# Performance work log

Hardware: AMD Instinct MI355X
Metric: run time of the kernel (lower is better)

The kernel has to match this reference:

```python
"""Hybrid decoder residual block: Griffin-style parallel branches with sigmoid gates.

Inputs:  x (BATCH, SEQ, D_MODEL) float32 plus per-layer parameters stacked on a
leading DEPTH axis.  Output: (BATCH, SEQ, D_MODEL).

Per layer (sandwich RMSNorm around each sub-layer):
  u   = RMSNorm_pre(x)
  one combined input projection u @ w_in -> [q | k | v | ssm_in | gate_attn | gate_ssm]
  branch A: causal differential attention (NoPE), 8 heads, each with two 64-d
            softmax maps; (p1 - lambda p2) @ v, per-head RMSNorm, * (1 - lambda_init)
  branch B: S5 diagonal complex SSM, 64 groups of 16 channels, each group drives
            one 64-d complex state (ZOH, associative scan), y = Re(C s) + D u,
            then GELU + half-GLU
  merge:    m = sig(g_a) * (yA @ Wa) + sig(g_s) * (yB @ Ws);  mix = m @ w_out
  x   = x + RMSNorm_post(mix)
  x   = x + RMSNorm_post(SwiGLU(RMSNorm_pre(x)))
"""
import math
import jax, jax.numpy as jnp
from jax import lax
import numpy as np

D_MODEL = 2048
BATCH = 4
SEQ = 8192
DEPTH = 1

ATTN_WIDTH = D_MODEL // 2
HEAD_DIM = 64
N_DIFF_HEADS = ATTN_WIDTH // (2 * HEAD_DIM)
SSM_WIDTH = D_MODEL // 2
SSM_GROUP = 16
N_SSM_GROUPS = SSM_WIDTH // SSM_GROUP
SSM_STATE = 64
D_FF = -(-8 * D_MODEL // (3 * 256)) * 256
IN_COLS = 3 * ATTN_WIDTH + SSM_WIDTH + 2 * D_MODEL
Q_BLOCK = 128
EPS = 1e-6
DT_MIN = 1e-3
DT_MAX = 1e-1
NEG_INF = -1e30


def _rms_norm(x, w):
    xf = x.astype(jnp.float32)
    y = xf * lax.rsqrt(jnp.mean(xf * xf, axis=-1, keepdims=True) + EPS)
    return (y * w.astype(jnp.float32)).astype(x.dtype)


def _lambda_init(layer_idx):
    return 0.8 - 0.6 * math.exp(-0.3 * layer_idx)


def _diff_attention(q, k, v, lam, lam_init, subln_w):
    bsz, seq, n_heads, _, dh = q.shape
    e = v.shape[-1]
    scale = dh ** -0.5
    n_blocks = seq // Q_BLOCK
    kpos = jnp.arange(seq)

    def one_block(i):
        start = i * Q_BLOCK
        qb = lax.dynamic_slice_in_dim(q, start, Q_BLOCK, axis=1)
        s = jnp.einsum('bqhcd,bkhcd->bhcqk', qb, k).astype(jnp.float32) * scale
        qpos = start + jnp.arange(Q_BLOCK)
        causal = kpos[None, :] <= qpos[:, None]
        s = jnp.where(causal, s, NEG_INF)
        p = jax.nn.softmax(s, axis=-1)
        a = p[:, :, 0] - lam * p[:, :, 1]
        return jnp.einsum('bhqk,bkhe->bqhe', a.astype(v.dtype), v)

    o = lax.map(one_block, jnp.arange(n_blocks))
    o = jnp.moveaxis(o, 0, 1).reshape(bsz, seq, n_heads, e)
    o = _rms_norm(o, subln_w) * (1.0 - lam_init)
    return o.reshape(bsz, seq, n_heads * e)


def _ssm_binop(left, right):
    a1, b1 = left
    a2, b2 = right
    return a1 * a2, a2 * b1 + b2


def _s5_groups(u, a_re, a_im, log_dt, b_re, b_im, c_re, c_im, d_skip):
    f32 = jnp.float32
    lam = lax.complex(a_re.astype(f32), a_im.astype(f32))
    dt = jnp.exp(log_dt.astype(f32))[:, None]
    a_bar = jnp.exp(lam * dt)
    b = lax.complex(b_re.astype(f32), b_im.astype(f32))
    b_bar = ((a_bar - 1.0) / lam)[..., None] * b
    c = lax.complex(c_re.astype(f32), c_im.astype(f32))
    d = d_skip.astype(f32)

    def one_sequence(u_seq):
        uf = u_seq.astype(f32)
        bu = jnp.einsum('gph,lgh->lgp', b_bar, uf.astype(jnp.complex64))
        a_seq = jnp.broadcast_to(a_bar, bu.shape)
        _, states = lax.associative_scan(_ssm_binop, (a_seq, bu), axis=0)
        y = jnp.einsum('ghp,lgp->lgh', c, states).real + d * uf
        return y.astype(u_seq.dtype)

    return lax.map(one_sequence, u)


def setup_inputs(seed: int = 0) -> dict:
    key = jax.random.key(seed)
    ks = jax.random.split(key, 32)
    f32 = jnp.float32

    def nrm(k, shape, scale):
        return jax.random.normal(k, shape, f32) * scale

    def gain(k, shape):
        return 1.0 + 0.01 * jax.random.normal(k, shape, f32)

    L_, G, P, H = DEPTH, N_SSM_GROUPS, SSM_STATE, SSM_GROUP
    x = jax.random.normal(ks[0], (BATCH, SEQ, D_MODEL), f32)
    a_re = -0.5 + 0.01 * jax.random.normal(ks[1], (L_, G, P), f32)
    a_im = math.pi * jnp.arange(P, dtype=f32)[None, None, :] + 0.01 * jax.random.normal(ks[2], (L_, G, P), f32)
    log_dt = jax.random.uniform(ks[3], (L_, G), f32, math.log(DT_MIN), math.log(DT_MAX))
    return {
        "x": x,
        "w_in": nrm(ks[4], (L_, D_MODEL, IN_COLS), D_MODEL ** -0.5),
        "lambda_q1": nrm(ks[5], (L_, HEAD_DIM), 0.1),
        "lambda_k1": nrm(ks[6], (L_, HEAD_DIM), 0.1),
        "lambda_q2": nrm(ks[7], (L_, HEAD_DIM), 0.1),
        "lambda_k2": nrm(ks[8], (L_, HEAD_DIM), 0.1),
        "subln_w": gain(ks[9], (L_, 2 * HEAD_DIM)),
        "ssm_a_re": a_re,
        "ssm_a_im": a_im,
        "ssm_log_dt": log_dt,
        "ssm_b_re": nrm(ks[10], (L_, G, P, H), (2 * H) ** -0.5),
        "ssm_b_im": nrm(ks[11], (L_, G, P, H), (2 * H) ** -0.5),
        "ssm_c_re": nrm(ks[12], (L_, G, H, P), P ** -0.5),
        "ssm_c_im": nrm(ks[13], (L_, G, H, P), P ** -0.5),
        "ssm_d": nrm(ks[14], (L_, G, H), 1.0),
        "w_glu": nrm(ks[15], (L_, SSM_WIDTH, SSM_WIDTH), SSM_WIDTH ** -0.5),
        "b_glu": nrm(ks[16], (L_, SSM_WIDTH), 0.01),
        "w_attn_branch": nrm(ks[17], (L_, ATTN_WIDTH, D_MODEL), ATTN_WIDTH ** -0.5),
        "w_ssm_branch": nrm(ks[18], (L_, SSM_WIDTH, D_MODEL), SSM_WIDTH ** -0.5),
        "w_out": nrm(ks[19], (L_, D_MODEL, D_MODEL), D_MODEL ** -0.5),
        "norm_mix_pre": gain(ks[20], (L_, D_MODEL)),
        "norm_mix_post": gain(ks[21], (L_, D_MODEL)),
        "w_ffn_gate": nrm(ks[22], (L_, D_MODEL, D_FF), D_MODEL ** -0.5),
        "w_ffn_up": nrm(ks[23], (L_, D_MODEL, D_FF), D_MODEL ** -0.5),
        "w_ffn_down": nrm(ks[24], (L_, D_FF, D_MODEL), D_FF ** -0.5),
        "norm_ffn_pre": gain(ks[25], (L_, D_MODEL)),
        "norm_ffn_post": gain(ks[26], (L_, D_MODEL)),
    }


def reference(x, w_in, lambda_q1, lambda_k1, lambda_q2, lambda_k2, subln_w,
              ssm_a_re, ssm_a_im, ssm_log_dt, ssm_b_re, ssm_b_im, ssm_c_re, ssm_c_im,
              ssm_d, w_glu, b_glu, w_attn_branch, w_ssm_branch, w_out,
              norm_mix_pre, norm_mix_post, w_ffn_gate, w_ffn_up, w_ffn_down,
              norm_ffn_pre, norm_ffn_post):
    bsz, seq, _ = x.shape
    splits = np.cumsum([ATTN_WIDTH, ATTN_WIDTH, ATTN_WIDTH, SSM_WIDTH, D_MODEL]).tolist()
    h = x
    for l in range(DEPTH):
        lam_init = _lambda_init(l)
        u = _rms_norm(h, norm_mix_pre[l])
        proj = u @ w_in[l]
        q, k, v, s_in, g_a, g_s = jnp.split(proj, splits, axis=-1)
        q = q.reshape(bsz, seq, N_DIFF_HEADS, 2, HEAD_DIM)
        k = k.reshape(bsz, seq, N_DIFF_HEADS, 2, HEAD_DIM)
        v = v.reshape(bsz, seq, N_DIFF_HEADS, 2 * HEAD_DIM)
        f32 = jnp.float32
        lam = (jnp.exp(jnp.sum(lambda_q1[l].astype(f32) * lambda_k1[l].astype(f32)))
               - jnp.exp(jnp.sum(lambda_q2[l].astype(f32) * lambda_k2[l].astype(f32)))
               + lam_init)
        y_a = _diff_attention(q, k, v, lam, lam_init, subln_w[l])

        s_u = s_in.reshape(bsz, seq, N_SSM_GROUPS, SSM_GROUP)
        y_s = _s5_groups(s_u, ssm_a_re[l], ssm_a_im[l], ssm_log_dt[l], ssm_b_re[l],
                         ssm_b_im[l], ssm_c_re[l], ssm_c_im[l], ssm_d[l])
        y_s = jax.nn.gelu(y_s.reshape(bsz, seq, SSM_WIDTH))
        y_s = y_s * jax.nn.sigmoid(y_s @ w_glu[l] + b_glu[l])

        merged = (jax.nn.sigmoid(g_a) * (y_a @ w_attn_branch[l])
                  + jax.nn.sigmoid(g_s) * (y_s @ w_ssm_branch[l]))
        h = h + _rms_norm(merged @ w_out[l], norm_mix_post[l])
        z = _rms_norm(h, norm_ffn_pre[l])
        f = (jax.nn.silu(z @ w_ffn_gate[l]) * (z @ w_ffn_up[l])) @ w_ffn_down[l]
        h = h + _rms_norm(f, norm_ffn_post[l])
    return h
```

## Files before the change

kernel.hip:

```cpp
#include <hip/hip_runtime.h>
#include <cstdio>
#include <cstdint>
constexpr size_t AWS_Q = 256ull << 20, AWS_K = 320ull << 20, AWS_V = 384ull << 20, AWS_OLO = 768ull << 20, AWS_OHI = 832ull << 20, AWS_YA = 128ull << 20, AWS_SW = 768 * 1024;
__device__ __forceinline__ int tid_now() { int t = threadIdx.x; asm volatile("" : "+v"(t)); return t; }
namespace pg8 {
#define PG8_LAS __attribute__((address_space(3)))
typedef unsigned short bf16_t;
typedef short bf16x8 __attribute__((ext_vector_type(8)));
typedef float f32x4 __attribute__((ext_vector_type(4)));
typedef unsigned u32x4 __attribute__((ext_vector_type(4)));
constexpr int BM = 256, BK = 64, HALF = 128, HTB = HALF * BK * 2  , STAGE_BYTES = 8 * HTB, NXCD = 8, WGM = 8;

__host__ __device__ __forceinline__ int lds_byte(int r, int c) { const int st = (r >> 4) * 2 + (c >> 5), rr = r & 15, cc = c & 31, ob = rr * 64 + cc * 2; return st * 1024 + (ob ^ (((ob >> 9) & 1) << 5)); }
__host__ __device__ __forceinline__ void stage_rc(int b, int& R, int& C) { const int st = b / 1024, sb = b % 1024, swz = sb ^ (((sb >> 9) & 1) << 5); R = (st >> 1) * 16 + swz / 64; C = (st & 1) * 32 + (swz % 64) / 2; }
__host__ __device__ __forceinline__ int perm32(int rho) { const int n = rho >> 4, i = rho & 15; return 8 * (i >> 2) + 4 * n + (i & 3); }

struct Unit { int pm, pn; };
struct Gemm { const bf16_t* A; const bf16_t* Bt; int M, N, K; int t8 = 0; };

struct StaticOrder {
    int nM, nN, nwg, G, c;
    __host__ __device__ void init(int M, int N, int G_, int c_) { nM = M / BM; nN = N / BM; nwg = nM * nN; G = G_; c = c_; }
    __host__ __device__ bool next(int i, Unit& u) const {
        const long L = (long)i * G + c; if (L >= nwg) return false;
// ... 569 lines not shown
#pragma unroll
                for (int bj = 0; bj < 2; ++bj) { const size_t o = ro + bj * HALF, ox = rx + bj * HALF; pg8::f32x4 v0 = acc[ai][bj][m][0], v1 = acc[ai][bj][m][1];
                    if (MODE == 2) { f32x4 a0, a1; unpack8(*(const u32x4v*)(aux1 + ox), a0, a1); v0 = v0 + bv[bj][0]; v1 = v1 + bv[bj][1];
#pragma unroll
                        for (int e = 0; e < 4; ++e) { v0[e] = a0[e] * sigmoidf_(v0[e]); v1[e] = a1[e] * sigmoidf_(v1[e]); } }
                    if (MODE == 3) { f32x4 a0, a1; unpack8(*(const u32x4v*)(aux1 + ox), a0, a1); v0 = v0 * a0; v1 = v1 * a1; }
                    if (MODE == 4) { f32x4 a0, a1, g0, g1; unpack8(*(const u32x4v*)(aux1 + ox), a0, a1); unpack8(*(const u32x4v*)(aux2 + ox), g0, g1); v0 = a0 + g0 * v0; v1 = a1 + g1 * v1; }
                    *(u32x4v*)(O + o) = pack8(v0, v1); } }
    }
};
struct Gated {
    static constexpr bool PERM = true, AFTER_DRAIN = false, MID_HOOK = true;
    bf16_t* O; int ldc; const bf16_t* ga; const bf16_t* gs;
    __device__ __forceinline__ int mid_t(int nt) const { return nt >> 1; }
    __device__ __forceinline__ void mid(pg8::f32x4 (&acc)[2][2][4][2], const Unit& u, int wr, int wc, int fr, int fq) const {
        int row0 = u.pm * BM + wr * 64 + fr; const int col0 = u.pn * BM + wc * 32 + 8 * fq;
        asm volatile("" : "+v"(row0));
#pragma unroll
        for (int ai = 0; ai < 2; ++ai)
#pragma unroll
            for (int m = 0; m < 4; ++m) { const size_t ro = (size_t)(row0 + ai * HALF + m * 16) * ldc + col0;
#pragma unroll
                for (int bj = 0; bj < 2; ++bj) { const size_t o = ro + bj * HALF; f32x4 a0, a1, g0, g1; unpack8(*(const u32x4v*)(ga + o), a0, a1); unpack8(*(const u32x4v*)(gs + o), g0, g1);
#pragma unroll
                    for (int e = 0; e < 4; ++e) { acc[ai][bj][m][0][e] *= a0[e] * __builtin_amdgcn_rcpf(g0[e]); acc[ai][bj][m][1][e] *= a1[e] * __builtin_amdgcn_rcpf(g1[e]); } }
                if (m & 1) asm volatile("" ::: "memory"); }
    }
    __device__ __forceinline__ void operator()(const pg8::f32x4 (&acc)[2][2][4][2], const Unit& u, int wr, int wc, int fr, int fq) const {
        const int row0 = u.pm * BM + wr * 64 + fr; const int col0 = u.pn * BM + wc * 32 + 8 * fq;
#pragma unroll
        for (int ai = 0; ai < 2; ++ai)
#pragma unroll
            for (int m = 0; m < 4; ++m) { const size_t ro = (size_t)(row0 + ai * HALF + m * 16) * ldc + col0;
#pragma unroll
                for (int bj = 0; bj < 2; ++bj) { const size_t o = ro + bj * HALF; f32x4 g0, g1; unpack8(*(const u32x4v*)(gs + o), g0, g1);
                    *(u32x4v*)(O + o) = pack8(acc[ai][bj][m][0] * g0, acc[ai][bj][m][1] * g1); } }
    }
};
struct PlainMix {
    static constexpr bool PERM = true, AFTER_DRAIN = false, MID_HOOK = true;
    bf16_t* O; int ldc; int t8; float undo;
    __device__ __forceinline__ int mid_t(int) const { return t8; }
    __device__ __forceinline__ void mid(pg8::f32x4 (&acc)[2][2][4][2], const Unit&, int, int, int, int) const {
#pragma unroll
        for (int ai = 0; ai < 2; ++ai)
#pragma unroll
            for (int bj = 0; bj < 2; ++bj)
#pragma unroll
                for (int m = 0; m < 4; ++m) { acc[ai][bj][m][0] = acc[ai][bj][m][0] * undo; acc[ai][bj][m][1] = acc[ai][bj][m][1] * undo; }
    }
    __device__ __forceinline__ void operator()(const pg8::f32x4 (&acc)[2][2][4][2], const Unit& u, int wr, int wc, int fr, int fq) const {
        const int row0 = u.pm * BM + wr * 64 + fr; const int col0 = u.pn * BM + wc * 32 + 8 * fq;
#pragma unroll
        for (int ai = 0; ai < 2; ++ai)
#pragma unroll
            for (int m = 0; m < 4; ++m) { const size_t ro = (size_t)(row0 + ai * HALF + m * 16) * ldc + col0;
#pragma unroll
                for (int bj = 0; bj < 2; ++bj) *(u32x4v*)(O + ro + bj * HALF) = pack8(acc[ai][bj][m][0], acc[ai][bj][m][1]); }
    }
};
struct SwiGlu {
    static constexpr bool PERM = true, AFTER_DRAIN = false, MID_HOOK = false;
    unsigned char* O; int pitch; int h8; float s8;
    __device__ __forceinline__ void operator()(const pg8::f32x4 (&acc)[2][2][4][2], const Unit& u, int wr, int wc, int fr, int fq) const {
        const int row0 = u.pm * BM + wr * 64 + fr; const int col0 = u.pn * HALF + wc * 32 + 8 * fq; const bool f8 = (u.pn * HALF) < h8;
#pragma unroll
        for (int ai = 0; ai < 2; ++ai)
#pragma unroll
            for (int m = 0; m < 4; ++m) { pg8::f32x4 g0 = acc[ai][0][m][0], g1 = acc[ai][0][m][1]; const pg8::f32x4 u0 = acc[ai][1][m][0], u1 = acc[ai][1][m][1];
#pragma unroll
                for (int e = 0; e < 4; ++e) { g0[e] = g0[e] * sigmoidf_(g0[e]) * u0[e]; g1[e] = g1[e] * sigmoidf_(g1[e]) * u1[e]; }
                unsigned char* rowp = O + (size_t)(row0 + ai * HALF + m * 16) * pitch;
                if (f8) { u32x2v o; o.x = pk4_fp8(g0[0] * s8, g0[1] * s8, g0[2] * s8, g0[3] * s8); o.y = pk4_fp8(g1[0] * s8, g1[1] * s8, g1[2] * s8, g1[3] * s8); *(u32x2v*)(rowp + col0) = o; }
                else *(u32x4v*)(rowp + h8 + 2 * (col0 - h8)) = pack8(g0, g1); }
    }
};
}

__device__ __forceinline__ void p0_transpose_item(const float* W, int K, int N, bf16* WT, int gu, LAS float* scr, int item, int lane, int ldk = 0, int koff = 0) {
    if (ldk == 0) ldk = K;
    const int nblk = N / 32, kb = item / nblk, nb = item % nblk, k0 = 64 * kb, n0 = 32 * nb;
    int drow0 = n0; if (gu) drow0 = (n0 >> 7) * 256 + (n0 & 127) + (gu == 2 ? 128 : 0);
#pragma unroll 8
    for (int i = 0; i < 32; ++i) { const int kk = 2 * i + (lane >> 5); scr[kk * 33 + (lane & 31)] = W[(size_t)(k0 + kk) * N + n0 + (lane & 31)]; }
    asm volatile("s_waitcnt lgkmcnt(0)" ::: "memory");
    const int c = lane & 7;
#pragma unroll
    for (int j = 0; j < 4; ++j) { const int n = (lane >> 3) + 8 * j; const LAS float* s = scr + (8 * c) * 33 + n;
        u32x4v o; o.x = pkbf(s[0 * 33], s[1 * 33]); o.y = pkbf(s[2 * 33], s[3 * 33]); o.z = pkbf(s[4 * 33], s[5 * 33]); o.w = pkbf(s[6 * 33], s[7 * 33]);
        *(u32x4v*)(WT + (size_t)(drow0 + n) * ldk + koff + k0 + 8 * c) = o; }
    asm volatile("s_waitcnt lgkmcnt(0)" ::: "memory");
}
__device__ __forceinline__ void p0_transpose_item_fp8(const float* W, int K, int N, unsigned char* WT, int drow0, float scale, LAS float* scr, int k0, int n0, int lane) {
#pragma unroll 8
    for (int i = 0; i < 32; ++i) { const int kk = 2 * i + (lane >> 5); scr[kk * 33 + (lane & 31)] = W[(size_t)(k0 + kk) * N + n0 + (lane & 31)]; }
    asm volatile("s_waitcnt lgkmcnt(0)" ::: "memory");
    const int c = lane & 7;
#pragma unroll
    for (int j = 0; j < 4; ++j) { const int n = (lane >> 3) + 8 * j; const LAS float* s = scr + (8 * c) * 33 + n;
        u32x2v o; o.x = pk4_fp8(s[0 * 33] * scale, s[1 * 33] * scale, s[2 * 33] * scale, s[3 * 33] * scale); o.y = pk4_fp8(s[4 * 33] * scale, s[5 * 33] * scale, s[6 * 33] * scale, s[7 * 33] * scale);
        *(u32x2v*)(WT + (size_t)(drow0 + n) * K + k0 + 8 * c) = o; }
    asm volatile("s_waitcnt lgkmcnt(0)" ::: "memory");
}
__device__ __forceinline__ void cvt_item(const float* W, int K, int N, bf16* WT, int gu, int item, int lane, int ldk = 0, int koff = 0) {
    if (ldk == 0) ldk = K;
    const int nblk = N / 32, kb = item / nblk, nb = item % nblk, k0 = 64 * kb, n0 = 32 * nb, n = lane & 31, kh = lane >> 5;
    int drow0 = n0; if (gu) drow0 = (n0 >> 7) * 256 + (n0 & 127) + (gu == 2 ? 128 : 0);
    float v[32];
#pragma unroll
    for (int i = 0; i < 32; ++i) v[i] = W[(size_t)(k0 + 32 * kh + i) * N + n0 + n];
#pragma unroll
    for (int c4 = 0; c4 < 4; ++c4) { u32x4v o; o.x = pkbf(v[8 * c4], v[8 * c4 + 1]); o.y = pkbf(v[8 * c4 + 2], v[8 * c4 + 3]); o.z = pkbf(v[8 * c4 + 4], v[8 * c4 + 5]); o.w = pkbf(v[8 * c4 + 6], v[8 * c4 + 7]);
        *(u32x4v*)(WT + (size_t)(drow0 + n) * ldk + koff + k0 + 32 * kh + 8 * c4) = o; }
}
__device__ __forceinline__ void cvt_item_fp8(const float* W, int K  , int N, unsigned char* WT, int drow0, float scale, int k0, int n0, int lane) {
    const int n = lane & 31, kh = lane >> 5;
    float v[32];
#pragma unroll
    for (int i = 0; i < 32; ++i) v[i] = W[(size_t)(k0 + 32 * kh + i) * N + n0 + n] * scale;
#pragma unroll
    for (int c4 = 0; c4 < 4; ++c4) { u32x2v o; o.x = pk4_fp8(v[8 * c4], v[8 * c4 + 1], v[8 * c4 + 2], v[8 * c4 + 3]); o.y = pk4_fp8(v[8 * c4 + 4], v[8 * c4 + 5], v[8 * c4 + 6], v[8 * c4 + 7]);
        *(u32x2v*)(WT + (size_t)(drow0 + n) * K + k0 + 32 * kh + 8 * c4) = o; }
}
__device__ __forceinline__ void rms_row_to_bf16(const float* xrow, const float* w, bf16* orow, unsigned char* orow8, int lane) {
    const f32x4* xr = (const f32x4*)xrow + lane; const f32x4* wr = (const f32x4*)w + lane;
    f32x4 v[8]; float s = 0.f;
#pragma unroll
    for (int j = 0; j < 8; ++j) { v[j] = xr[64 * j]; s += (v[j].x * v[j].x + v[j].y * v[j].y) + (v[j].z * v[j].z + v[j].w * v[j].w); }
    const float r = 1.0f / sqrtf(wave_sum(s) * (1.f / DMOD) + EPS);
    u32x2v* o8 = (u32x2v*)orow + lane;
#pragma unroll
    for (int j = 0; j < 8; ++j) { const f32x4 ww = wr[64 * j]; const f32x4 y = v[j] * r * ww; u32x2v o; o.x = pkbf(y.x, y.y); o.y = pkbf(y.z, y.w); o8[64 * j] = o;
        ((unsigned*)orow8)[lane + 64 * j] = pk4_fp8(y.x, y.y, y.z, y.w); }
}
__device__ __forceinline__ double dexp(double x) {
    const double y = x * (1.0 / 64.0); double t = 1.0, s = 1.0;
    for (int k = 1; k <= 14; ++k) { t *= y / (double)k; s += t; }
    for (int i = 0; i < 6; ++i) s *= s;
    return s;
}
__device__ __forceinline__ void dsincos(double th, double& sn, double& cs) {
    const double TWO_PI = 6.283185307179586476925;
    const double r = th - TWO_PI * __builtin_rint(th / TWO_PI), r2 = r * r;
    double ts = r, tc = 1.0; sn = r; cs = 1.0;
    for (int k = 1; k <= 17; ++k) { tc *= -r2 / (double)((2 * k - 1) * (2 * k)); cs += tc; ts *= -r2 / (double)((2 * k) * (2 * k + 1)); sn += ts; }
}
__device__ __forceinline__ void ssm_param(int g, int p, const float* a_re, const float* a_im, const float* log_dt, const float* b_re, const float* b_im, const float* c_re, const float* c_im,
                                          float* ABAR, bf16* BF, bf16* CF) {
    const double dt = dexp((double)log_dt[g]);
    const double lr = (double)a_re[g * 64 + p], li = (double)a_im[g * 64 + p];
    const double mag = dexp(lr * dt); double sn, cs; dsincos(li * dt, sn, cs);
    const double ar = mag * cs, ai = mag * sn;
    ABAR[(g * 64 + p) * 2 + 0] = (float)ar; ABAR[(g * 64 + p) * 2 + 1] = (float)ai;
    const double nr = ar - 1.0, ni = ai, den = lr * lr + li * li;
    const double cr = (nr * lr + ni * li) / den, ci = (ni * lr - nr * li) / den;
    const int n = p >> 1, jodd = p & 1;
    for (int h = 0; h < 16; ++h) {
        const double br = (double)b_re[(g * 64 + p) * 16 + h], bi = (double)b_im[(g * 64 + p) * 16 + h];
        const float bbr = (float)(cr * br - ci * bi), bbi = (float)(cr * bi + ci * br);
        const int hi = h >> 3, jj = h & 7;
        BF[((size_t)(g * 4 + 0 + jodd) * 64 + (n + 32 * hi)) * 8 + jj] = (bf16)(pkbf(bbr, 0.f) & 0xffffu);
        BF[((size_t)(g * 4 + 2 + jodd) * 64 + (n + 32 * hi)) * 8 + jj] = (bf16)(pkbf(bbi, 0.f) & 0xffffu);
    }
    for (int comp = 0; comp < 2; ++comp) { const int k = p + 64 * comp, kk = k >> 5, kg = (k >> 3) & 3, jj = k & 7;
        for (int ch = 0; ch < 16; ++ch) { const float v = comp == 0 ? c_re[(g * 16 + ch) * 64 + p] : -c_im[(g * 16 + ch) * 64 + p];
            CF[((size_t)(g * 4 + kk) * 64 + (ch + 16 * kg)) * 8 + jj] = (bf16)(pkbf(v, 0.f) & 0xffffu); } }
}

__device__ __forceinline__ float gelu_tanh(float x) { const float z = 0.7978845608028654f * (x + 0.044715f * x * x * x); return x * sigmoidf_(2.0f * z); }
__device__ __forceinline__ void ssm_phase(LAS unsigned char* lds, const bf16* SIN, const float* ABAR, const bf16* BF, const bf16* CF, const float* dskip, bf16* YS, int wid, int lane, int G) {
    typedef float f32x2v __attribute__((ext_vector_type(2)));
    LAS f32x2v* END = (LAS f32x2v*)lds;
    LAS unsigned char* tile = lds + 8192 + wid * 8704;
    const int n = lane & 31, hi = lane >> 5;
    for (int unit = blockIdx.x; unit < BATCH * 64; unit += G) {
        const int b = unit >> 6, g = unit & 63;
        const f32x2v aA = *(const f32x2v*)(ABAR + (g * 64 + 2 * n) * 2), aB = *(const f32x2v*)(ABAR + (g * 64 + 2 * n + 1) * 2);
        bf16x8v bfr[4], cfr[4];
#pragma unroll
        for (int j = 0; j < 4; ++j) { bfr[j] = *(const bf16x8v*)(BF + ((size_t)(g * 4 + j) * 64 + lane) * 8); cfr[j] = *(const bf16x8v*)(CF + ((size_t)(g * 4 + j) * 64 + lane) * 8); }
        const int aseg = (n >> 2) & 1, atok = (n & 3) + 4 * (n >> 3);
        const bf16* uptr = SIN + ((size_t)b * SEQ + (size_t)(2 * wid + aseg) * 512 + atok) * 1024 + g * 16 + 8 * hi;
        float sAr = 0.f, sAi = 0.f, sBr = 0.f, sBi = 0.f;
        const f32x16v zero16 = {0.f, 0.f, 0.f, 0.f, 0.f, 0.f, 0.f, 0.f, 0.f, 0.f, 0.f, 0.f, 0.f, 0.f, 0.f, 0.f};
#define SSM_SCAN(r) { const float nAr = fmaf(-aA.y, sAi, fmaf(aA.x, sAr, D0[r])), nAi = fmaf(aA.y, sAr, fmaf(aA.x, sAi, D2[r])); \
                      const float nBr = fmaf(-aB.y, sBi, fmaf(aB.x, sBr, D1[r])), nBi = fmaf(aB.y, sBr, fmaf(aB.x, sBi, D3[r])); sAr = nAr; sAi = nAi; sBr = nBr; sBi = nBi; }
        {
            bf16x8v ua = *(const bf16x8v*)uptr;
            for (int it = 0; it < 32; ++it) {
                const bf16x8v un = *(const bf16x8v*)(uptr + (size_t)((it + 1 < 32) ? it + 1 : it) * 16 * 1024);
                const f32x16v D0 = __builtin_amdgcn_mfma_f32_32x32x16_bf16(ua, bfr[0], zero16, 0, 0, 0), D1 = __builtin_amdgcn_mfma_f32_32x32x16_bf16(ua, bfr[1], zero16, 0, 0, 0);
                const f32x16v D2 = __builtin_amdgcn_mfma_f32_32x32x16_bf16(ua, bfr[2], zero16, 0, 0, 0), D3 = __builtin_amdgcn_mfma_f32_32x32x16_bf16(ua, bfr[3], zero16, 0, 0, 0);
#pragma unroll
                for (int r = 0; r < 16; ++r) SSM_SCAN(r)
                ua = un;
            }
        }
        END[(2 * wid + hi) * 64 + 2 * n] = (f32x2v){sAr, sAi}; END[(2 * wid + hi) * 64 + 2 * n + 1] = (f32x2v){sBr, sBi};
        __syncthreads();
        {
            f32x2v pA = aA, pB = aB;
#pragma unroll
            for (int i = 0; i < 9; ++i) { pA = (f32x2v){pA.x * pA.x - pA.y * pA.y, 2.f * pA.x * pA.y}; pB = (f32x2v){pB.x * pB.x - pB.y * pB.y, 2.f * pB.x * pB.y}; }
            sAr = 0.f; sAi = 0.f; sBr = 0.f; sBi = 0.f; const int myseg = 2 * wid + hi;
            for (int j = 0; j < 15; ++j) if (j < myseg) { const f32x2v eA = END[j * 64 + 2 * n], eB = END[j * 64 + 2 * n + 1];
                const float tAr = pA.x * sAr - pA.y * sAi + eA.x, tAi = pA.x * sAi + pA.y * sAr + eA.y, tBr = pB.x * sBr - pB.y * sBi + eB.x, tBi = pB.x * sBi + pB.y * sBr + eB.y;
                sAr = tAr; sAi = tAi; sBr = tBr; sBi = tBi; }
        }
        {
            const int tk = lane & 15, q4 = lane >> 4;
            const f32x4 dsk = *(const f32x4*)(dskip + g * 16 + 4 * q4);
// ... 22 lines not shown
                    *(u32x2v*)(YS + (erow0 + (size_t)s * 512 + (size_t)it * 16) * 1024 + g * 16 + 4 * q4) = o;
                }
                asm volatile("s_waitcnt lgkmcnt(0)" ::: "memory");
                ua = un;
            }
        }
#undef SSM_SCAN
        __syncthreads();
    }
}

#define XB_TMO      128
#define XB_XCNT(j)  (256  + 64 * (j))
#define XB_XSUB(j)  (1280 + 64 * (j))
#define XB_XGEN(j)  (2304 + 64 * (j))
#define XB_TOP      3328
#define XB_TOPGEN   3392
#define XCD_BAR_WORDS 3456
#define XB_SPIN_CAP (1u << 18)

__device__ __forceinline__ unsigned xb_ld(unsigned* p)              { return __hip_atomic_load(p, __ATOMIC_RELAXED, __HIP_MEMORY_SCOPE_AGENT); }
__device__ __forceinline__ unsigned xb_add(unsigned* p, unsigned v) { return __hip_atomic_fetch_add(p, v, __ATOMIC_RELAXED, __HIP_MEMORY_SCOPE_AGENT); }
__device__ __forceinline__ unsigned xb_xcc_id() { return (unsigned)__builtin_amdgcn_s_getreg((3 << 11) | 20) & 0xFu; }
#define XB_SPIN(cond, bar) do { unsigned _sp = 0; while (cond) { __builtin_amdgcn_s_sleep(1); \
    if ((++_sp & 255u) == 0u) { if (xb_ld(&(bar)[XB_TMO])) break; if (_sp > XB_SPIN_CAP) { atomicAdd(&(bar)[XB_TMO], 1u); break; } } } } while (0)

struct XcdBarrier {
    unsigned* bar; unsigned x;
    volatile LAS unsigned* st;
};

__device__ __forceinline__ XcdBarrier xcd_barrier_post(unsigned* bar, volatile LAS unsigned* st) {
    XcdBarrier b; b.bar = bar; b.x = xb_xcc_id(); b.st = st;
    if (threadIdx.x == 0) (void)xb_add(&bar[XB_XCNT(b.x)], 1u);
    return b;
}
__device__ __forceinline__ void xcd_barrier_complete(unsigned* bar, unsigned x, unsigned& nloc, unsigned& nx) {
    const unsigned G = gridDim.x * gridDim.y * gridDim.z;
    unsigned sum, cnt, mine, sp = 0u;
    for (;;) {
        sum = 0u; cnt = 0u; mine = 0u;
#pragma unroll
        for (unsigned j = 0; j < 16; ++j) { const unsigned c = xb_ld(&bar[XB_XCNT(j)]); sum += c; cnt += (c > 0u) ? 1u : 0u; mine = (j == x) ? c : mine; }
        if (sum == G) break;
        __builtin_amdgcn_s_sleep(1);
        if ((++sp & 255u) == 0u) { if (xb_ld(&bar[XB_TMO])) break; if (sp > XB_SPIN_CAP) { atomicAdd(&bar[XB_TMO], 1u); break; } }
    }
    nloc = mine > 0u ? mine : 1u; nx = cnt > 0u ? cnt : 1u;
}

__device__ __forceinline__ void xcd_barrier(const XcdBarrier& b) {
    asm volatile("s_waitcnt vmcnt(0)" ::: "memory");
    __syncthreads();
    if (threadIdx.x == 0) {
        unsigned* bar = b.bar;
        __builtin_amdgcn_s_waitcnt(0);
        unsigned nloc = b.st[0], nx = b.st[1];
        if (nloc == 0u) { xcd_barrier_complete(bar, b.x, nloc, nx); b.st[0] = nloc; b.st[1] = nx; }
        const unsigned old = xb_add(&bar[XB_XSUB(b.x)], 1u);
        const unsigned gen = old / nloc;
        if (old + 1u == (gen + 1u) * nloc) {
            __builtin_amdgcn_fence(__ATOMIC_RELEASE, "agent");
            asm volatile("s_waitcnt vmcnt(0)" ::: "memory");
            const unsigned og = xb_add(&bar[XB_TOP], 1u);
            const unsigned tg = og / nx;
            if (og + 1u == (tg + 1u) * nx) xb_add(&bar[XB_TOPGEN], 1u);
            else XB_SPIN(xb_ld(&bar[XB_TOPGEN]) == tg, bar);
            __builtin_amdgcn_fence(__ATOMIC_ACQUIRE, "agent");
            xb_add(&bar[XB_XGEN(b.x)], 1u);
            asm volatile("s_waitcnt vmcnt(0)" ::: "memory");
        } else {
            XB_SPIN(xb_ld(&bar[XB_XGEN(b.x)]) == gen, bar);
            __builtin_amdgcn_fence(__ATOMIC_ACQUIRE, "agent");
            asm volatile("s_waitcnt vmcnt(0)" ::: "memory");
        }
    }
    __syncthreads();
}

struct Args { const float* in[27]; float* out; unsigned char* ws; };
typedef __attribute__((address_space(4))) const Args* KArgs;
__device__ __forceinline__ KArgs kargs_now() { KArgs p = (KArgs)__builtin_amdgcn_kernarg_segment_ptr(); asm volatile("" : "+s"(p)); return p; }
#define WSP(off) ((bf16*)(ws + (off)))
__device__ __forceinline__ void deferred_weight_copies() {
    const KArgs A = kargs_now(); unsigned char* const ws = A->ws;
    const int tid = tid_now(), lane = tid & 63, wave = __builtin_amdgcn_readfirstlane(tid >> 6), G = gridDim.x, bx = blockIdx.x;
    const int vcu = (G % 8 == 0) ? (bx % 8) * (G / 8) + bx / 8 : bx, gw = vcu * NWAVES + wave, NGW = G * NWAVES;
    constexpr int I1 = (1024 / 64) * (1024 / 32), I2 = (1024 / 64) * (2048 / 32), I3 = I2, I4 = (2048 / 64) * (2048 / 32), I5 = (2048 / 64) * (FF / 32), I6 = I5, I7 = (FF / 64) * (2048 / 32);
    constexpr int ND = I1 + I2 + I3 + I4 + I5 + I6 + I7;
#pragma unroll 1
    for (int it = gw; it < ND; it += NGW) {
        int r = it;
        if (r < I1) { cvt_item(A->in[15], 1024, 1024, WSP(WS_WGLU), 0, r, lane); continue; } r -= I1;
        if (r < I2) { cvt_item(A->in[17], 1024, 2048, WSP(WS_WA), 0, r, lane, 2048, 0); continue; } r -= I2;
        if (r < I3) { cvt_item(A->in[18], 1024, 2048, WSP(WS_WA), 0, r, lane, 2048, 1024); continue; } r -= I3;
        if (r < I4) { cvt_item(A->in[19], 2048, 2048, WSP(WS_WOUT), 0, r, lane); continue; } r -= I4;
        if (r < I5) { cvt_item(A->in[22], 2048, FF, WSP(WS_WGU), 1, r, lane); continue; } r -= I5;
        if (r < I6) { cvt_item(A->in[23], 2048, FF, WSP(WS_WGU), 2, r, lane); continue; } r -= I6;
        { const int nb = r % 64, kb = r / 64;
          if (64 * kb < FFN_H8) cvt_item_fp8(A->in[24], ACT_PITCH, 2048, ws + WS_WD, 32 * nb, WD_S8, 64 * kb, 32 * nb, lane);
          else cvt_item(A->in[24], FF, 2048, WSP(WS_WD), 0, r, lane, ACT_PITCH / 2, -(FFN_H8 / 2)); }
    }
}
__global__ void __launch_bounds__(NTHR, 2) fwd_megakernel(Args args_unused) {
    extern __shared__ __attribute__((aligned(16))) unsigned char lds_raw[];
    cg::grid_group grid = cg::this_grid();
    LAS unsigned char* lds = (LAS unsigned char*)lds_raw;
    volatile LAS unsigned* xst = (volatile LAS unsigned*)(lds + 131072);
    if (threadIdx.x < 2) xst[threadIdx.x] = 0u;
    __syncthreads();
#define PH_COMMON  const KArgs A = kargs_now(); unsigned char* const ws = A->ws; const int tid = tid_now(), lane = tid & 63, wave = __builtin_amdgcn_readfirstlane(tid >> 6); \
    const int G = gridDim.x, bx = blockIdx.x; const int vcu = (G % 8 == 0) ? (bx % 8) * (G / 8) + bx / 8 : bx; const int gw = vcu * NWAVES + wave, NGW = G * NWAVES; \
    (void)ws; (void)lane; (void)wave; (void)vcu; (void)gw; (void)NGW;

    {
        PH_COMMON
        LAS float* scr = (LAS float*)(lds + wave * 16384);
        constexpr int I0 = (2048 / 64) * (NIN / 32), I1 = (1024 / 64) * (1024 / 32), I2 = (1024 / 64) * (2048 / 32), I3 = I2, I4 = (2048 / 64) * (2048 / 32),
                      I5 = (2048 / 64) * (FF / 32), I6 = I5, I7 = (FF / 64) * (2048 / 32);
        (void)I1; (void)I2; (void)I3; (void)I4; (void)I5; (void)I6; (void)I7;
        for (int it = gw; it < I0; it += NGW) {
            int r = it;
            if (r < I0) { const int nb = r % (NIN / 32), kb = r / (NIN / 32);
                if (nb < 128) p0_transpose_item(A->in[1], 2048, NIN, WSP(WS_WIN), 0, scr, r, lane);
                else p0_transpose_item_fp8(A->in[1], 2048, NIN, ws + WS_WG8, 32 * nb - 4096, GATE_WSCALE, scr, 64 * kb, 32 * nb, lane);
                }
        }
        const float* x = A->in[0]; const float* wpre = A->in[20]; bf16* U = WSP(WS_U);
        for (int m = gw; m < M; m += NGW) rms_row_to_bf16(x + (size_t)m * DMOD, wpre, U + (size_t)m * DMOD, ws + WS_U8 + (size_t)m * DMOD, lane);
        if (bx == 0 && tid < 128) ((unsigned*)(ws + WS_KMAX))[tid] = 0u;
        if (bx == 1 && tid < 128) ((float*)(ws + WS_SW))[tid] = A->in[6][tid] * 0.8f;
        if (bx == 0) for (int i = tid; i < XCD_BAR_WORDS; i += NTHR) ((unsigned*)ws)[i] = 0u;
        const int gt = bx * NTHR + tid;
        if (gt < 64 * 64) ssm_param(gt >> 6, gt & 63, A->in[7], A->in[8], A->in[9], A->in[10], A->in[11], A->in[12], A->in[13], (float*)(ws + WS_ABAR), WSP(WS_BF), WSP(WS_CF));
    }
    grid.sync();
    XcdBarrier xbar;
    { const KArgs A0 = kargs_now(); xbar = xcd_barrier_post((unsigned*)A0->ws, xst); }

    {
        PH_COMMON
        pg8::StaticOrder S; S.init(M, 4096, G, bx);
        pg8::Gemm g{WSP(WS_U), WSP(WS_WIN), M, 4096, 2048};
        epi::InProj E{(unsigned*)(ws + WS_KMAX), WSP(WS_Q), WSP(WS_GA), attn_body::C2, 0, 1.f};
        pg8::gemm_phase<epi::InProj, pg8::StaticOrder, true, true>(lds, g, S, E);
    }
    {
        PH_COMMON
        pg8::StaticOrder S; S.init(M, 4096, G, bx);
        pg8::Gemm g{(const bf16*)(ws + WS_U8), (const bf16*)(ws + WS_WG8), M, 4096, 1024};
        epi::InProj E{nullptr, WSP(WS_Q), WSP(WS_GA), attn_body::C2, 4096, 1.f / GATE_WSCALE};
        pg8::gemm_phase<epi::InProj, pg8::StaticOrder, true, true, true>(lds, g, S, E);
    }
    xcd_barrier(xbar);

    {
        PH_COMMON
        ssm_phase(lds, WSP(WS_SIN), (const float*)(ws + WS_ABAR), WSP(WS_BF), WSP(WS_CF), A->in[14], WSP(WS_YS), wave, lane, G);
    }
    {
        PH_COMMON
        const float d1 = wave_sum(A->in[2][lane] * A->in[3][lane]), d2 = wave_sum(A->in[4][lane] * A->in[5][lane]);
        const float lam = __uint_as_float(__builtin_amdgcn_readfirstlane(__float_as_uint(__expf(d1) - __expf(d2) + 0.2f)));
        static_assert(AWS_Q == WS_Q && AWS_K == WS_K && AWS_V == WS_V && AWS_OLO == WS_OLO && AWS_OHI == WS_OHI && AWS_YA == WS_YA && AWS_SW == WS_SW, "attention body offsets vs d_ws map");
        for (int w = vcu; w < 256; w += G) {
            const int bhd = w >> 3, s = w & 7, b = bhd >> 3, hd = bhd & 7;
            for (int j = 0; j < 4; ++j) { const int qb = (j == 0) ? s : (j == 1) ? 15 - s : (j == 2) ? 16 + s : 31 - s;
#pragma unroll 1
                for (int cmap = 0; cmap < 2; ++cmap) { const int hh = 2 * hd + cmap, bh = b * 16 + hh;
                    const float kmax = 1.01f * sqrtf(__uint_as_float(__builtin_amdgcn_readfirstlane(__hip_atomic_load((unsigned*)(ws + WS_KMAX) + 2 * bh, __ATOMIC_RELAXED, __HIP_MEMORY_SCOPE_AGENT)))
                                                   + __uint_as_float(__builtin_amdgcn_readfirstlane(__hip_atomic_load((unsigned*)(ws + WS_KMAX) + 2 * bh + 1, __ATOMIC_RELAXED, __HIP_MEMORY_SCOPE_AGENT))));
                    attn_body::attn_unit<8>(b, hh, qb, ws, (char*)lds_raw, kmax, cmap, lam);
                    if (2 * j + cmap == (vcu & 7)) deferred_weight_copies(); } }
        }
    }
    xcd_barrier(xbar);

    {
        PH_COMMON
        pg8::Gemm g{WSP(WS_YS), WSP(WS_WGLU), M, 1024, 1024}; pg8::StaticOrder S; S.init(M, 1024, G, bx);
        epi::Ew<2> E{WSP(WS_YA) + 1024, 2048, WSP(WS_YS), nullptr, A->in[16], 1024};
        pg8::gemm_phase<epi::Ew<2>, pg8::StaticOrder, true, true>(lds, g, S, E);
    }
    xcd_barrier(xbar);

    {
        PH_COMMON
        pg8::Gemm g{WSP(WS_YA), WSP(WS_WA), M, 2048, 2048}; pg8::StaticOrder S; S.init(M, 2048, G, bx);
        epi::Gated E{WSP(WS_MERGED), 2048, WSP(WS_GA), WSP(WS_GS)};
        pg8::gemm_phase<epi::Gated, pg8::StaticOrder, true, true>(lds, g, S, E);
    }
    xcd_barrier(xbar);
    {
        PH_COMMON
        pg8::Gemm g{WSP(WS_MERGED), WSP(WS_WOUT), M, 2048, 2048}; pg8::StaticOrder S; S.init(M, 2048, G, bx);
        epi::Ew<0> E{WSP(WS_MIX), 2048, nullptr, nullptr, nullptr, 0};
        pg8::gemm_phase<epi::Ew<0>, pg8::StaticOrder, true, true>(lds, g, S, E);
    }
    xcd_barrier(xbar);
    {
        PH_COMMON
        bf16* Z = WSP(WS_U); const bf16* MIX = WSP(WS_MIX); const float* x = A->in[0]; const float* wpost = A->in[21]; const float* wpre2 = A->in[25];
        for (int m = gw; m < M; m += NGW) {
            const f32x4* xr = (const f32x4*)(x + (size_t)m * DMOD) + lane; const u32x2v* mr = (const u32x2v*)(MIX + (size_t)m * DMOD) + lane;
            f32x4 xv[8], mv[8]; float ss = 0.f;
#pragma unroll
            for (int j = 0; j < 8; ++j) { xv[j] = xr[64 * j]; const u32x2v w = mr[64 * j]; mv[j] = (f32x4){bf_lo(w.x), bf_hi(w.x), bf_lo(w.y), bf_hi(w.y)};
                ss += (mv[j].x * mv[j].x + mv[j].y * mv[j].y) + (mv[j].z * mv[j].z + mv[j].w * mv[j].w); }
            const float r1 = 1.0f / sqrtf(wave_sum(ss) * (1.f / DMOD) + EPS); float s2 = 0.f;
#pragma unroll
            for (int j = 0; j < 8; ++j) { const f32x4 w1 = ((const f32x4*)wpost)[lane + 64 * j]; xv[j] = xv[j] + mv[j] * r1 * w1;
                s2 += (xv[j].x * xv[j].x + xv[j].y * xv[j].y) + (xv[j].z * xv[j].z + xv[j].w * xv[j].w); }
            const float r2 = 1.0f / sqrtf(wave_sum(s2) * (1.f / DMOD) + EPS);
            u32x2v* zr = (u32x2v*)(Z + (size_t)m * DMOD) + lane;
#pragma unroll
            for (int j = 0; j < 8; ++j) { const f32x4 w2 = ((const f32x4*)wpre2)[lane + 64 * j]; const f32x4 y = xv[j] * r2 * w2; u32x2v o; o.x = pkbf(y.x, y.y); o.y = pkbf(y.z, y.w); zr[64 * j] = o; }
        }
    }
    xcd_barrier(xbar);
    {
        PH_COMMON
        pg8::Gemm g{WSP(WS_U), WSP(WS_WGU), M, NGU, 2048}; pg8::StaticOrder S; S.init(M, NGU, G, bx);
        epi::SwiGlu E{ws + WS_ACT, ACT_PITCH, FFN_H8, ACT_S8};
        pg8::gemm_phase<epi::SwiGlu, pg8::StaticOrder, true, true>(lds, g, S, E);
    }
    xcd_barrier(xbar);
    {
        PH_COMMON
        pg8::Gemm g{WSP(WS_ACT), WSP(WS_WD), M, 2048, ACT_PITCH / 2, FFN_T8}; pg8::StaticOrder S; S.init(M, 2048, G, bx);
        epi::PlainMix E{WSP(WS_F), 2048, FFN_T8, 1.f / (ACT_S8 * WD_S8)};
        pg8::gemm_phase<epi::PlainMix, pg8::StaticOrder, true, true, false, true>(lds, g, S, E);
    }
    xcd_barrier(xbar);
    {
        PH_COMMON
        float* out = A->out; const float* x = A->in[0]; const bf16* MIX = WSP(WS_MIX); const bf16* Fb = WSP(WS_F); const float* wpost = A->in[21]; const float* wpost2 = A->in[26];
        for (int m = gw; m < M; m += NGW) {
            const f32x4* xr = (const f32x4*)(x + (size_t)m * DMOD) + lane; const u32x2v* mr = (const u32x2v*)(MIX + (size_t)m * DMOD) + lane; const u32x2v* fr = (const u32x2v*)(Fb + (size_t)m * DMOD) + lane;
            f32x4 xv[8], mv[8], fv[8]; float ss = 0.f, sf = 0.f;
#pragma unroll
            for (int j = 0; j < 8; ++j) { xv[j] = xr[64 * j]; const u32x2v w = mr[64 * j]; mv[j] = (f32x4){bf_lo(w.x), bf_hi(w.x), bf_lo(w.y), bf_hi(w.y)};
                const u32x2v wf = fr[64 * j]; fv[j] = (f32x4){bf_lo(wf.x), bf_hi(wf.x), bf_lo(wf.y), bf_hi(wf.y)};
                ss += (mv[j].x * mv[j].x + mv[j].y * mv[j].y) + (mv[j].z * mv[j].z + mv[j].w * mv[j].w);
                sf += (fv[j].x * fv[j].x + fv[j].y * fv[j].y) + (fv[j].z * fv[j].z + fv[j].w * fv[j].w); }
            const float r1 = 1.0f / sqrtf(wave_sum(ss) * (1.f / DMOD) + EPS), r3 = 1.0f / sqrtf(wave_sum(sf) * (1.f / DMOD) + EPS);
            f32x4* orow = (f32x4*)(out + (size_t)m * DMOD) + lane;
#pragma unroll
            for (int j = 0; j < 8; ++j) { const f32x4 w1 = ((const f32x4*)wpost)[lane + 64 * j], w3 = ((const f32x4*)wpost2)[lane + 64 * j];
                const f32x4 h = xv[j] + mv[j] * r1 * w1; orow[64 * j] = h + fv[j] * r3 * w3; }
        }
    }
}

extern "C" void kernel_launch(void* const* d_in, const int* in_sizes, int n_in, void* d_out, int out_size, void* d_ws, size_t ws_size, hipStream_t stream) {
    static int grid = 0;
    if (grid == 0) {
        if (n_in != 27 || in_sizes[0] != M * DMOD || out_size != M * DMOD || ws_size < WS_END) {
            fprintf(stderr, "kernel_launch: unexpected shapes: n_in %d in0 %d out %d ws %zu (need %zu)\n", n_in, n_in > 0 ? in_sizes[0] : -1, out_size, ws_size, (size_t)WS_END); grid = -1; return; }
        int dev = 0, cus = 0, per_cu = 0;
        (void)hipGetDevice(&dev); (void)hipDeviceGetAttribute(&cus, hipDeviceAttributeMultiprocessorCount, dev);
        if (hipFuncSetAttribute((const void*)fwd_megakernel, hipFuncAttributeMaxDynamicSharedMemorySize, LDS_BYTES) != hipSuccess) { fprintf(stderr, "kernel_launch: hipFuncSetAttribute failed\n"); grid = -1; return; }
        if (hipOccupancyMaxActiveBlocksPerMultiprocessor(&per_cu, (const void*)fwd_megakernel, NTHR, LDS_BYTES) != hipSuccess || per_cu < 1) { fprintf(stderr, "kernel_launch: occupancy query says %d\n", per_cu); per_cu = 1; }
        (void)hipGetLastError();
        grid = cus * per_cu;
    }
    if (grid < 0) return;
    Args a{};
    for (int i = 0; i < 27; ++i) a.in[i] = (const float*)d_in[i];
    a.out = (float*)d_out; a.ws = (unsigned char*)d_ws;
    void* kargs[] = {&a};
    const hipError_t e = hipLaunchCooperativeKernel((const void*)fwd_megakernel, dim3(grid), dim3(NTHR), kargs, LDS_BYTES, stream);
    if (e != hipSuccess) fprintf(stderr, "kernel_launch: cooperative launch failed: %s (grid %d)\n", hipGetErrorString(e), grid);
}
```

Before: 4.502 ms.

## Move all weight conversions into phase 0 and use nontemporal streaming loads/stores

Weight transpose/convert work that used to be deferred and interleaved into the attention phase now runs entirely in the initial phase, using the LDS-staged transpose path for all weights instead of the register-based converter. Streaming reads of x, mix and FFN outputs and the final output store are marked nontemporal to reduce cache pollution. The change removes load imbalance inside attention but lengthens the serial prologue before the first GEMM, and nontemporal hints may hurt if the data is reused.

```diff
diff --git a/kernel.hip b/kernel.hip
--- a/kernel.hip
+++ b/kernel.hip
@@ -675,7 +675,7 @@
     const int nblk = N / 32, kb = item / nblk, nb = item % nblk, k0 = 64 * kb, n0 = 32 * nb;
     int drow0 = n0; if (gu) drow0 = (n0 >> 7) * 256 + (n0 & 127) + (gu == 2 ? 128 : 0);
 #pragma unroll 8
-    for (int i = 0; i < 32; ++i) { const int kk = 2 * i + (lane >> 5); scr[kk * 33 + (lane & 31)] = W[(size_t)(k0 + kk) * N + n0 + (lane & 31)]; }
+    for (int i = 0; i < 32; ++i) { const int kk = 2 * i + (lane >> 5); scr[kk * 33 + (lane & 31)] = __builtin_nontemporal_load(&W[(size_t)(k0 + kk) * N + n0 + (lane & 31)]); }
     asm volatile("s_waitcnt lgkmcnt(0)" ::: "memory");
     const int c = lane & 7;
 #pragma unroll
@@ -686,7 +686,7 @@
 }
 __device__ __forceinline__ void p0_transpose_item_fp8(const float* W, int K, int N, unsigned char* WT, int drow0, float scale, LAS float* scr, int k0, int n0, int lane) {
 #pragma unroll 8
-    for (int i = 0; i < 32; ++i) { const int kk = 2 * i + (lane >> 5); scr[kk * 33 + (lane & 31)] = W[(size_t)(k0 + kk) * N + n0 + (lane & 31)]; }
+    for (int i = 0; i < 32; ++i) { const int kk = 2 * i + (lane >> 5); scr[kk * 33 + (lane & 31)] = __builtin_nontemporal_load(&W[(size_t)(k0 + kk) * N + n0 + (lane & 31)]); }
     asm volatile("s_waitcnt lgkmcnt(0)" ::: "memory");
     const int c = lane & 7;
 #pragma unroll
@@ -695,31 +695,11 @@
         *(u32x2v*)(WT + (size_t)(drow0 + n) * K + k0 + 8 * c) = o; }
     asm volatile("s_waitcnt lgkmcnt(0)" ::: "memory");
 }
-__device__ __forceinline__ void cvt_item(const float* W, int K, int N, bf16* WT, int gu, int item, int lane, int ldk = 0, int koff = 0) {
-    if (ldk == 0) ldk = K;
-    const int nblk = N / 32, kb = item / nblk, nb = item % nblk, k0 = 64 * kb, n0 = 32 * nb, n = lane & 31, kh = lane >> 5;
-    int drow0 = n0; if (gu) drow0 = (n0 >> 7) * 256 + (n0 & 127) + (gu == 2 ? 128 : 0);
-    float v[32];
-#pragma unroll
-    for (int i = 0; i < 32; ++i) v[i] = W[(size_t)(k0 + 32 * kh + i) * N + n0 + n];
-#pragma unroll
-    for (int c4 = 0; c4 < 4; ++c4) { u32x4v o; o.x = pkbf(v[8 * c4], v[8 * c4 + 1]); o.y = pkbf(v[8 * c4 + 2], v[8 * c4 + 3]); o.z = pkbf(v[8 * c4 + 4], v[8 * c4 + 5]); o.w = pkbf(v[8 * c4 + 6], v[8 * c4 + 7]);
-        *(u32x4v*)(WT + (size_t)(drow0 + n) * ldk + koff + k0 + 32 * kh + 8 * c4) = o; }
-}
-__device__ __forceinline__ void cvt_item_fp8(const float* W, int K  , int N, unsigned char* WT, int drow0, float scale, int k0, int n0, int lane) {
-    const int n = lane & 31, kh = lane >> 5;
-    float v[32];
-#pragma unroll
-    for (int i = 0; i < 32; ++i) v[i] = W[(size_t)(k0 + 32 * kh + i) * N + n0 + n] * scale;
-#pragma unroll
-    for (int c4 = 0; c4 < 4; ++c4) { u32x2v o; o.x = pk4_fp8(v[8 * c4], v[8 * c4 + 1], v[8 * c4 + 2], v[8 * c4 + 3]); o.y = pk4_fp8(v[8 * c4 + 4], v[8 * c4 + 5], v[8 * c4 + 6], v[8 * c4 + 7]);
-        *(u32x2v*)(WT + (size_t)(drow0 + n) * K + k0 + 32 * kh + 8 * c4) = o; }
-}
 __device__ __forceinline__ void rms_row_to_bf16(const float* xrow, const float* w, bf16* orow, unsigned char* orow8, int lane) {
     const f32x4* xr = (const f32x4*)xrow + lane; const f32x4* wr = (const f32x4*)w + lane;
     f32x4 v[8]; float s = 0.f;
 #pragma unroll
-    for (int j = 0; j < 8; ++j) { v[j] = xr[64 * j]; s += (v[j].x * v[j].x + v[j].y * v[j].y) + (v[j].z * v[j].z + v[j].w * v[j].w); }
+    for (int j = 0; j < 8; ++j) { v[j] = __builtin_nontemporal_load(&xr[64 * j]); s += (v[j].x * v[j].x + v[j].y * v[j].y) + (v[j].z * v[j].z + v[j].w * v[j].w); }
     const float r = 1.0f / sqrtf(wave_sum(s) * (1.f / DMOD) + EPS);
     u32x2v* o8 = (u32x2v*)orow + lane;
 #pragma unroll
@@ -908,26 +888,6 @@
 typedef __attribute__((address_space(4))) const Args* KArgs;
 __device__ __forceinline__ KArgs kargs_now() { KArgs p = (KArgs)__builtin_amdgcn_kernarg_segment_ptr(); asm volatile("" : "+s"(p)); return p; }
 #define WSP(off) ((bf16*)(ws + (off)))
-__device__ __forceinline__ void deferred_weight_copies() {
-    const KArgs A = kargs_now(); unsigned char* const ws = A->ws;
-    const int tid = tid_now(), lane = tid & 63, wave = __builtin_amdgcn_readfirstlane(tid >> 6), G = gridDim.x, bx = blockIdx.x;
-    const int vcu = (G % 8 == 0) ? (bx % 8) * (G / 8) + bx / 8 : bx, gw = vcu * NWAVES + wave, NGW = G * NWAVES;
-    constexpr int I1 = (1024 / 64) * (1024 / 32), I2 = (1024 / 64) * (2048 / 32), I3 = I2, I4 = (2048 / 64) * (2048 / 32), I5 = (2048 / 64) * (FF / 32), I6 = I5, I7 = (FF / 64) * (2048 / 32);
-    constexpr int ND = I1 + I2 + I3 + I4 + I5 + I6 + I7;
-#pragma unroll 1
-    for (int it = gw; it < ND; it += NGW) {
-        int r = it;
-        if (r < I1) { cvt_item(A->in[15], 1024, 1024, WSP(WS_WGLU), 0, r, lane); continue; } r -= I1;
-        if (r < I2) { cvt_item(A->in[17], 1024, 2048, WSP(WS_WA), 0, r, lane, 2048, 0); continue; } r -= I2;
-        if (r < I3) { cvt_item(A->in[18], 1024, 2048, WSP(WS_WA), 0, r, lane, 2048, 1024); continue; } r -= I3;
-        if (r < I4) { cvt_item(A->in[19], 2048, 2048, WSP(WS_WOUT), 0, r, lane); continue; } r -= I4;
-        if (r < I5) { cvt_item(A->in[22], 2048, FF, WSP(WS_WGU), 1, r, lane); continue; } r -= I5;
-        if (r < I6) { cvt_item(A->in[23], 2048, FF, WSP(WS_WGU), 2, r, lane); continue; } r -= I6;
-        { const int nb = r % 64, kb = r / 64;
-          if (64 * kb < FFN_H8) cvt_item_fp8(A->in[24], ACT_PITCH, 2048, ws + WS_WD, 32 * nb, WD_S8, 64 * kb, 32 * nb, lane);
-          else cvt_item(A->in[24], FF, 2048, WSP(WS_WD), 0, r, lane, ACT_PITCH / 2, -(FFN_H8 / 2)); }
-    }
-}
 __global__ void __launch_bounds__(NTHR, 2) fwd_megakernel(Args args_unused) {
     extern __shared__ __attribute__((aligned(16))) unsigned char lds_raw[];
     cg::grid_group grid = cg::this_grid();
@@ -944,13 +904,22 @@
         LAS float* scr = (LAS float*)(lds + wave * 16384);
         constexpr int I0 = (2048 / 64) * (NIN / 32), I1 = (1024 / 64) * (1024 / 32), I2 = (1024 / 64) * (2048 / 32), I3 = I2, I4 = (2048 / 64) * (2048 / 32),
                       I5 = (2048 / 64) * (FF / 32), I6 = I5, I7 = (FF / 64) * (2048 / 32);
-        (void)I1; (void)I2; (void)I3; (void)I4; (void)I5; (void)I6; (void)I7;
-        for (int it = gw; it < I0; it += NGW) {
+        constexpr int NITEMS = I0 + I1 + I2 + I3 + I4 + I5 + I6 + I7;
+        for (int it = gw; it < NITEMS; it += NGW) {
             int r = it;
             if (r < I0) { const int nb = r % (NIN / 32), kb = r / (NIN / 32);
                 if (nb < 128) p0_transpose_item(A->in[1], 2048, NIN, WSP(WS_WIN), 0, scr, r, lane);
                 else p0_transpose_item_fp8(A->in[1], 2048, NIN, ws + WS_WG8, 32 * nb - 4096, GATE_WSCALE, scr, 64 * kb, 32 * nb, lane);
-                }
+                continue; } r -= I0;
+            if (r < I1) { p0_transpose_item(A->in[15], 1024, 1024, WSP(WS_WGLU), 0, scr, r, lane); continue; } r -= I1;
+            if (r < I2) { p0_transpose_item(A->in[17], 1024, 2048, WSP(WS_WA), 0, scr, r, lane, 2048, 0); continue; } r -= I2;
+            if (r < I3) { p0_transpose_item(A->in[18], 1024, 2048, WSP(WS_WA), 0, scr, r, lane, 2048, 1024); continue; } r -= I3;
+            if (r < I4) { p0_transpose_item(A->in[19], 2048, 2048, WSP(WS_WOUT), 0, scr, r, lane); continue; } r -= I4;
+            if (r < I5) { p0_transpose_item(A->in[22], 2048, FF, WSP(WS_WGU), 1, scr, r, lane); continue; } r -= I5;
+            if (r < I6) { p0_transpose_item(A->in[23], 2048, FF, WSP(WS_WGU), 2, scr, r, lane); continue; } r -= I6;
+            { const int nb = r % 64, kb = r / 64;
+              if (64 * kb < FFN_H8) p0_transpose_item_fp8(A->in[24], ACT_PITCH, 2048, ws + WS_WD, 32 * nb, WD_S8, scr, 64 * kb, 32 * nb, lane);
+              else p0_transpose_item(A->in[24], FF, 2048, WSP(WS_WD), 0, scr, r, lane, ACT_PITCH / 2, -(FFN_H8 / 2)); }
         }
         const float* x = A->in[0]; const float* wpre = A->in[20]; bf16* U = WSP(WS_U);
         for (int m = gw; m < M; m += NGW) rms_row_to_bf16(x + (size_t)m * DMOD, wpre, U + (size_t)m * DMOD, ws + WS_U8 + (size_t)m * DMOD, lane);
@@ -996,8 +965,7 @@
                 for (int cmap = 0; cmap < 2; ++cmap) { const int hh = 2 * hd + cmap, bh = b * 16 + hh;
                     const float kmax = 1.01f * sqrtf(__uint_as_float(__builtin_amdgcn_readfirstlane(__hip_atomic_load((unsigned*)(ws + WS_KMAX) + 2 * bh, __ATOMIC_RELAXED, __HIP_MEMORY_SCOPE_AGENT)))
                                                    + __uint_as_float(__builtin_amdgcn_readfirstlane(__hip_atomic_load((unsigned*)(ws + WS_KMAX) + 2 * bh + 1, __ATOMIC_RELAXED, __HIP_MEMORY_SCOPE_AGENT))));
-                    attn_body::attn_unit<8>(b, hh, qb, ws, (char*)lds_raw, kmax, cmap, lam);
-                    if (2 * j + cmap == (vcu & 7)) deferred_weight_copies(); } }
+                    attn_body::attn_unit<8>(b, hh, qb, ws, (char*)lds_raw, kmax, cmap, lam); } }
         }
     }
     xcd_barrier(xbar);
@@ -1031,7 +999,7 @@
             const f32x4* xr = (const f32x4*)(x + (size_t)m * DMOD) + lane; const u32x2v* mr = (const u32x2v*)(MIX + (size_t)m * DMOD) + lane;
             f32x4 xv[8], mv[8]; float ss = 0.f;
 #pragma unroll
-            for (int j = 0; j < 8; ++j) { xv[j] = xr[64 * j]; const u32x2v w = mr[64 * j]; mv[j] = (f32x4){bf_lo(w.x), bf_hi(w.x), bf_lo(w.y), bf_hi(w.y)};
+            for (int j = 0; j < 8; ++j) { xv[j] = __builtin_nontemporal_load(&xr[64 * j]); const u32x2v w = mr[64 * j]; mv[j] = (f32x4){bf_lo(w.x), bf_hi(w.x), bf_lo(w.y), bf_hi(w.y)};
                 ss += (mv[j].x * mv[j].x + mv[j].y * mv[j].y) + (mv[j].z * mv[j].z + mv[j].w * mv[j].w); }
             const float r1 = 1.0f / sqrtf(wave_sum(ss) * (1.f / DMOD) + EPS); float s2 = 0.f;
 #pragma unroll
@@ -1065,15 +1033,15 @@
             const f32x4* xr = (const f32x4*)(x + (size_t)m * DMOD) + lane; const u32x2v* mr = (const u32x2v*)(MIX + (size_t)m * DMOD) + lane; const u32x2v* fr = (const u32x2v*)(Fb + (size_t)m * DMOD) + lane;
             f32x4 xv[8], mv[8], fv[8]; float ss = 0.f, sf = 0.f;
 #pragma unroll
-            for (int j = 0; j < 8; ++j) { xv[j] = xr[64 * j]; const u32x2v w = mr[64 * j]; mv[j] = (f32x4){bf_lo(w.x), bf_hi(w.x), bf_lo(w.y), bf_hi(w.y)};
-                const u32x2v wf = fr[64 * j]; fv[j] = (f32x4){bf_lo(wf.x), bf_hi(wf.x), bf_lo(wf.y), bf_hi(wf.y)};
+            for (int j = 0; j < 8; ++j) { xv[j] = __builtin_nontemporal_load(&xr[64 * j]); const u32x2v w = __builtin_nontemporal_load(&mr[64 * j]); mv[j] = (f32x4){bf_lo(w.x), bf_hi(w.x), bf_lo(w.y), bf_hi(w.y)};
+                const u32x2v wf = __builtin_nontemporal_load(&fr[64 * j]); fv[j] = (f32x4){bf_lo(wf.x), bf_hi(wf.x), bf_lo(wf.y), bf_hi(wf.y)};
                 ss += (mv[j].x * mv[j].x + mv[j].y * mv[j].y) + (mv[j].z * mv[j].z + mv[j].w * mv[j].w);
                 sf += (fv[j].x * fv[j].x + fv[j].y * fv[j].y) + (fv[j].z * fv[j].z + fv[j].w * fv[j].w); }
             const float r1 = 1.0f / sqrtf(wave_sum(ss) * (1.f / DMOD) + EPS), r3 = 1.0f / sqrtf(wave_sum(sf) * (1.f / DMOD) + EPS);
             f32x4* orow = (f32x4*)(out + (size_t)m * DMOD) + lane;
 #pragma unroll
             for (int j = 0; j < 8; ++j) { const f32x4 w1 = ((const f32x4*)wpost)[lane + 64 * j], w3 = ((const f32x4*)wpost2)[lane + 64 * j];
-                const f32x4 h = xv[j] + mv[j] * r1 * w1; orow[64 * j] = h + fv[j] * r3 * w3; }
+                const f32x4 h = xv[j] + mv[j] * r1 * w1; __builtin_nontemporal_store(h + fv[j] * r3 * w3, &orow[64 * j]); }
         }
     }
 }
```

Measured after the change: 4.480 ms, median of 2. No clear change (-0.5%).
